# Kernel tuning notes

Measured on AMD Instinct MI355X. Metric: run time of the kernel, lower is better.

Reference implementation:

```python
import jax, jax.numpy as jnp
from jax import lax
import numpy as np

D_MODEL = 2048
BATCH = 1
SEQ = 8192
DEPTH = 4

GRID_W = 64
CTX_LEN = 256
EPS = 1e-6
N_MOD = 6
N_BRANCH = 4
BRANCH_W = D_MODEL // 4
A_HEADS = 8
A_KV_HEADS = 2
A_HEAD_DIM = BRANCH_W // A_HEADS
A_WINDOW = 128
A_BLOCK = 128
ROPE_THETA = 10000.0
B_HEADS = 8
B_HEAD_DIM = BRANCH_W // B_HEADS
NB_ROWS = 8
NB_COLS = 16
C_WIDTH = BRANCH_W
C_BLOCKS = 4
C_BLOCK_W = C_WIDTH // C_BLOCKS
C_CONV = 4
C_POW = 8.0
D_WIDTH = BRANCH_W
D_CONV = 3
FFN_HIDDEN = -(-(8 * D_MODEL) // (3 * 256)) * 256
COL_SIZES = (A_HEADS * A_HEAD_DIM, A_KV_HEADS * A_HEAD_DIM, A_KV_HEADS * A_HEAD_DIM,
             BRANCH_W, BRANCH_W, BRANCH_W,
             C_WIDTH, C_WIDTH,
             D_WIDTH, D_WIDTH, D_WIDTH,
             N_BRANCH * D_MODEL)
IN_COLS = sum(COL_SIZES)


F32 = jnp.float32


def _rmsnorm(x, g):
    x32 = x.astype(F32)
    y = x32 * lax.rsqrt(jnp.mean(x32 * x32, axis=-1, keepdims=True) + EPS)
    return y.astype(x.dtype) * g


def _modulate(xn, shift, scale):
    return xn * (1 + scale) + shift


def _split_cols(z):
    return jnp.split(z, np.cumsum(COL_SIZES)[:-1].tolist(), axis=-1)


def _heads(z, n, d):
    return z.reshape(z.shape[0], z.shape[1], n, d)


def _rope_1d(x, pos):
    half = x.shape[-1] // 2
    freqs = ROPE_THETA ** (-jnp.arange(half, dtype=F32) / half)
    ang = pos.astype(F32)[:, None] * freqs[None, :]
    cos = jnp.cos(ang)[None, :, None, :]
    sin = jnp.sin(ang)[None, :, None, :]
    x32 = x.astype(F32)
    x1, x2 = x32[..., :half], x32[..., half:]
    return jnp.concatenate([x1 * cos - x2 * sin, x1 * sin + x2 * cos], axis=-1).astype(x.dtype)


def _rope_2d(x, row, col):
    d = x.shape[-1] // 2
    return jnp.concatenate([_rope_1d(x[..., :d], row), _rope_1d(x[..., d:], col)], axis=-1)


def _dwconv(x, w, left):
    K, T = w.shape[0], x.shape[1]
    xp = jnp.pad(x, ((0, 0), (left, K - 1 - left), (0, 0)))
    out = xp[:, 0:T] * w[0]
    for j in range(1, K):
        out = out + xp[:, j:j + T] * w[j]
    return out


def _window_gqa(q, k, v, qc, kc, vc, sink, with_ctx):
    bsz, seq = q.shape[0], q.shape[1]
    nb = seq // A_BLOCK
    grp = A_HEADS // A_KV_HEADS
    scale = A_HEAD_DIM ** -0.5
    qb = q.reshape(bsz, nb, A_BLOCK, A_KV_HEADS, grp, A_HEAD_DIM)

    def band(t):
        tp = jnp.pad(t, ((0, 0), (A_BLOCK, A_BLOCK), (0, 0), (0, 0)))
        tp = tp.reshape(bsz, nb + 2, A_BLOCK, A_KV_HEADS, A_HEAD_DIM)
        return jnp.concatenate([tp[:, :-2], tp[:, 1:-1], tp[:, 2:]], axis=2)

    kb, vb = band(k), band(v)
    qpos = jnp.arange(seq).reshape(nb, A_BLOCK)
    kpos = (jnp.arange(nb) * A_BLOCK - A_BLOCK)[:, None] + jnp.arange(3 * A_BLOCK)[None, :]
    mask = ((jnp.abs(qpos[:, :, None] - kpos[:, None, :]) <= A_WINDOW)
            & (kpos >= 0)[:, None, :] & (kpos < seq)[:, None, :])
    s_loc = jnp.einsum('bnqhgd,bnkhd->bnhgqk', qb, kb).astype(F32) * scale
    s_loc = jnp.where(mask[None, :, None, None], s_loc, -jnp.inf)
    s_ctx = jnp.einsum('bnqhgd,blhd->bnhgql', qb, kc).astype(F32) * scale
    sink_g = sink.astype(F32).reshape(A_KV_HEADS, grp)
    s_sink = jnp.broadcast_to(sink_g[None, None, :, :, None, None], s_loc.shape[:-1] + (1,))
    p = jax.nn.softmax(jnp.concatenate([s_loc, s_ctx, s_sink], axis=-1), axis=-1).astype(v.dtype)
    nk, nc = 3 * A_BLOCK, kc.shape[1]
    o = (jnp.einsum('bnhgqk,bnkhd->bnqhgd', p[..., :nk], vb)
         + jnp.einsum('bnhgql,blhd->bnqhgd', p[..., nk:nk + nc], vc))
    o = o.reshape(bsz, seq, A_HEADS * A_HEAD_DIM)
    if not with_ctx:
        return o, None
    L = qc.shape[1]
    qcg = qc.reshape(bsz, L, A_KV_HEADS, grp, A_HEAD_DIM)
    sc = jnp.einsum('blhgd,bmhd->bhglm', qcg, kc).astype(F32) * scale
    sc_sink = jnp.broadcast_to(sink_g[None, :, :, None, None], sc.shape[:-1] + (1,))
    pc = jax.nn.softmax(jnp.concatenate([sc, sc_sink], axis=-1), axis=-1).astype(vc.dtype)
    oc = jnp.einsum('bhglm,bmhd->blhgd', pc[..., :L], vc).reshape(bsz, L, A_HEADS * A_HEAD_DIM)
    return o, oc


def _neighbourhood_attn(q, k, v, qc, kc, vc, rel_bias, with_ctx):
    bsz, seq = q.shape[0], q.shape[1]
    rows = seq // GRID_W
    wr = min(NB_ROWS, rows)
    scale = B_HEAD_DIM ** -0.5
    r = jnp.arange(rows)
    row_idx = jnp.clip(r - wr // 2, 0, rows - wr)[:, None] + jnp.arange(wr)[None, :]
    cq = jnp.arange(GRID_W)
    cstart = jnp.clip(cq - NB_COLS // 2, 0, GRID_W - NB_COLS)
    col_ok = (cq[None, :] >= cstart[:, None]) & (cq[None, :] < cstart[:, None] + NB_COLS)
    dr = row_idx - r[:, None] + NB_ROWS - 1
    dc = jnp.clip(cq[None, :] - cq[:, None] + NB_COLS - 1, 0, 2 * NB_COLS - 2)
    bias = rel_bias.astype(F32)[:, dr[:, None, :, None], dc[None, :, None, :]]
    q5 = q.reshape(bsz, rows, GRID_W, B_HEADS, B_HEAD_DIM)

    def gather_rows(t):
        return t.reshape(bsz, rows, GRID_W, B_HEADS, B_HEAD_DIM)[:, row_idx]

    k6, v6 = gather_rows(k), gather_rows(v)
    s_loc = jnp.einsum('brqhd,brikhd->bhrqik', q5, k6).astype(F32) * scale + bias[None]
    s_loc = jnp.where(col_ok[:, None, :], s_loc, -jnp.inf).reshape(bsz, B_HEADS, rows, GRID_W, wr * GRID_W)
    s_ctx = jnp.einsum('brqhd,blhd->bhrql', q5, kc).astype(F32) * scale
    p = jax.nn.softmax(jnp.concatenate([s_loc, s_ctx], axis=-1), axis=-1).astype(v.dtype)
    nk = wr * GRID_W
    p_loc = p[..., :nk].reshape(bsz, B_HEADS, rows, GRID_W, wr, GRID_W)
    o = (jnp.einsum('bhrqik,brikhd->brqhd', p_loc, v6)
         + jnp.einsum('bhrql,blhd->brqhd', p[..., nk:], vc))
    o = o.reshape(bsz, seq, B_HEADS * B_HEAD_DIM)
    if not with_ctx:
        return o, None
    L = qc.shape[1]
    sc = jnp.einsum('blhd,bmhd->bhlm', qc, kc).astype(F32) * scale
    pc = jax.nn.softmax(sc, axis=-1).astype(vc.dtype)
    oc = jnp.einsum('bhlm,bmhd->blhd', pc, vc).reshape(bsz, L, B_HEADS * B_HEAD_DIM)
    return o, oc


def _rglru_gates(u, w_a, b_a, w_x, b_x, lam):
    bsz, T, _ = u.shape
    u32 = u.astype(F32)
    ub = u32.reshape(bsz, T, C_BLOCKS, C_BLOCK_W)
    r = jax.nn.sigmoid(jnp.einsum('btnc,ncd->btnd', ub, w_a.astype(F32)).reshape(bsz, T, C_WIDTH) + b_a.astype(F32))
    i = jax.nn.sigmoid(jnp.einsum('btnc,ncd->btnd', ub, w_x.astype(F32)).reshape(bsz, T, C_WIDTH) + b_x.astype(F32))
    log_a = -C_POW * r * jax.nn.softplus(-lam.astype(F32))
    return jnp.exp(log_a), jnp.sqrt(-jnp.expm1(2.0 * log_a)) * (i * u32)


def _linear_scan(a, b, h0, reverse):
    def combine(e1, e2):
        return e1[0] * e2[0], e2[0] * e1[1] + e2[1]
    acum, bcum = lax.associative_scan(combine, (a, b), axis=1, reverse=reverse)
    return acum * h0[:, None, :] + bcum


def _rglru_bidir(xr, xrc, conv_w, conv_b, w_a, b_a, w_x, b_x, lam, with_ctx):
    u = _dwconv(xr, conv_w, C_CONV // 2) + conv_b
    uc = _dwconv(xrc, conv_w, C_CONV // 2) + conv_b
    lat, ctxs = [], []
    for d in range(2):
        rev = d == 1
        ac, bc = _rglru_gates(uc, w_a[d], b_a[d], w_x[d], b_x[d], lam[d])
        sc = _linear_scan(ac, bc, jnp.zeros_like(bc[:, 0]), rev)
        h0 = sc[:, 0] if rev else sc[:, -1]
        a, b = _rglru_gates(u, w_a[d], b_a[d], w_x[d], b_x[d], lam[d])
        lat.append(_linear_scan(a, b, h0, rev))
        ctxs.append(sc)
    h_lat = (lat[0] + lat[1]).astype(xr.dtype)
    h_ctx = (ctxs[0] + ctxs[1]).astype(xrc.dtype) if with_ctx else None
    return h_lat, h_ctx


def _merge(branches, gate_logits, b_gate, w_branch, w_out):
    g = jax.nn.sigmoid(gate_logits.reshape(gate_logits.shape[:-1] + (N_BRANCH, D_MODEL)) + b_gate)
    merged = g[..., 0, :] * (branches[0] @ w_branch[0])
    for k in range(1, N_BRANCH):
        merged = merged + g[..., k, :] * (branches[k] @ w_branch[k])
    return merged @ w_out


def _token_mixers(h, hc, row, col, w_in, b_gate, a_sink, nb_bias, c_conv_w, c_conv_b,
                  c_w_a, c_b_a, c_w_x, c_b_x, c_lam, d_conv_w, w_branch, w_out, with_ctx):
    qa, ka, va, qb, kb, vb, xr, gr, xd, bd, cd, gt = _split_cols(h @ w_in)
    qac, kac, vac, qbc, kbc, vbc, xrc, grc, xdc, bdc, cdc, gtc = _split_cols(hc @ w_in)
    ya, yac = _window_gqa(_rope_2d(_heads(qa, A_HEADS, A_HEAD_DIM), row, col),
                          _rope_2d(_heads(ka, A_KV_HEADS, A_HEAD_DIM), row, col),
                          _heads(va, A_KV_HEADS, A_HEAD_DIM),
                          _heads(qac, A_HEADS, A_HEAD_DIM), _heads(kac, A_KV_HEADS, A_HEAD_DIM),
                          _heads(vac, A_KV_HEADS, A_HEAD_DIM), a_sink, with_ctx)
    yb, ybc = _neighbourhood_attn(_heads(qb, B_HEADS, B_HEAD_DIM), _heads(kb, B_HEADS, B_HEAD_DIM),
                                  _heads(vb, B_HEADS, B_HEAD_DIM), _heads(qbc, B_HEADS, B_HEAD_DIM),
                                  _heads(kbc, B_HEADS, B_HEAD_DIM), _heads(vbc, B_HEADS, B_HEAD_DIM),
                                  nb_bias, with_ctx)
    hr, hrc = _rglru_bidir(xr, xrc, c_conv_w, c_conv_b, c_w_a, c_b_a, c_w_x, c_b_x, c_lam, with_ctx)
    yr = hr * jax.nn.gelu(gr)
    yd = bd * _dwconv(cd * xd, d_conv_w, D_CONV // 2)
    y = _merge([ya, yb, yr, yd], gt, b_gate, w_branch, w_out)
    if not with_ctx:
        return y, None
    yrc = hrc * jax.nn.gelu(grc)
    ydc = bdc * _dwconv(cdc * xdc, d_conv_w, D_CONV // 2)
    yc = _merge([yac, ybc, yrc, ydc], gtc, b_gate, w_branch, w_out)
    return y, yc


def _swiglu(h, w_ffn_in, w_ffn_out):
    g, u = jnp.split(h @ w_ffn_in, 2, axis=-1)
    return (jax.nn.silu(g) * u) @ w_ffn_out


def setup_inputs(seed: int = 0) -> dict:
    key = jax.random.key(seed)
    ks = jax.random.split(key, 26)
    n = jax.random.normal
    D = D_MODEL
    lam_u = jax.random.uniform(ks[16], (DEPTH, 2, C_WIDTH), F32, 0.9, 0.999)
    lam_s = lam_u ** (1.0 / C_POW)
    return {
        "x": n(ks[0], (BATCH, SEQ, D), F32),
        "c": n(ks[1], (BATCH, D), F32),
# ... rest of the reference not shown
```

## Files before the change

kernel.hip:

```cpp
#include <hip/hip_runtime.h>
#include <cstdio>
#include <cstdint>
namespace pg8 {
#define PG8_LAS __attribute__((address_space(3)))
typedef unsigned short bf16_t;
typedef short bf16x8 __attribute__((ext_vector_type(8)));
typedef float f32x4 __attribute__((ext_vector_type(4)));
typedef unsigned u32x4 __attribute__((ext_vector_type(4)));
constexpr int BM = 256, BK = 64, HALF = 128, HTB = HALF * BK * 2  , STAGE_BYTES = 8 * HTB, NXCD = 8, WGM = 8;

__host__ __device__ __forceinline__ int lds_byte(int r, int c) { const int st = (r >> 4) * 2 + (c >> 5), rr = r & 15, cc = c & 31, ob = rr * 64 + cc * 2; return st * 1024 + (ob ^ (((ob >> 9) & 1) << 5)); }
__host__ __device__ __forceinline__ void stage_rc(int b, int& R, int& C) { const int st = b / 1024, sb = b % 1024, swz = sb ^ (((sb >> 9) & 1) << 5); R = (st >> 1) * 16 + swz / 64; C = (st & 1) * 32 + (swz % 64) / 2; }
__host__ __device__ __forceinline__ int perm32(int rho) { const int n = rho >> 4, i = rho & 15; return 8 * (i >> 2) + 4 * n + (i & 3); }

struct Unit { int pm, pn; };
struct Gemm { const bf16_t* A; const bf16_t* Bt; int M, N, K; };

struct StaticOrder {
    int nM, nN, nwg, G, c;
    __host__ __device__ void init(int M, int N, int G_, int c_) { nM = M / BM; nN = N / BM; nwg = nM * nN; G = G_; c = c_; }
    __host__ __device__ bool next(int i, Unit& u) const {
        const long L = (long)i * G + c; if (L >= nwg) return false;
        int wgid = (int)L; { const int q = nwg / NXCD, r = nwg % NXCD, xcd = wgid % NXCD, off = wgid / NXCD; wgid = (xcd < r ? xcd * (q + 1) : r * (q + 1) + (xcd - r) * q) + off; }
        const int nig = WGM * nN, gid = wgid / nig, fm = gid * WGM, gsz = (nM - fm) < WGM ? (nM - fm) : WGM;
        u.pm = fm + ((wgid % nig) % gsz); u.pn = (wgid % nig) / gsz; return true;
    }
    __device__ __forceinline__ void a_ready(const Unit&) const {}
    __device__ __forceinline__ void done(const Unit&) const {}
};
typedef float f32x2 __attribute__((ext_vector_type(2)));
typedef __bf16 bf16x2_t __attribute__((ext_vector_type(2)));
__device__ __forceinline__ unsigned cvt_pk_bf16(float lo, float hi) { f32x2 v = {lo, hi}; bf16x2_t b = __builtin_convertvector(v, bf16x2_t); return __builtin_bit_cast(unsigned, b); }
__device__ __forceinline__ float sigmoidf_fast(float x) { return __builtin_amdgcn_rcpf(1.0f + __expf(-x)); }
__device__ __forceinline__ float bf2f(unsigned short b) { return __uint_as_float(((unsigned)b) << 16); }

struct EpiIn {
    static constexpr bool PERM = true, AFTER_DRAIN = false, HAS_MID = false;
    bf16_t* Z; bf16_t* G; const float* bgate; const float* ropec; const float* ropes;
    __device__ __forceinline__ void operator()(const f32x4 (&acc)[2][2][4][2], const Unit& u, int wr, int wc, int fr, int fq) const {
        const int row0 = u.pm * BM + wr * 64 + fr;
        if (u.pn >= 19) {
            const int col0 = (u.pn - 19) * BM + wc * 32 + 8 * fq;
            f32x4 bv[2][2];
#pragma unroll
            for (int bj = 0; bj < 2; ++bj)
#pragma unroll
                for (int n = 0; n < 2; ++n) bv[bj][n] = *(const f32x4*)(bgate + col0 + bj * HALF + 4 * n);
#pragma unroll
            for (int ai = 0; ai < 2; ++ai)
#pragma unroll
                for (int m = 0; m < 4; ++m) { bf16_t* rowp = G + (size_t)(row0 + ai * HALF + m * 16) * 8192 + col0;
#pragma unroll
                    for (int bj = 0; bj < 2; ++bj) { const f32x4 v0 = acc[ai][bj][m][0] + bv[bj][0], v1 = acc[ai][bj][m][1] + bv[bj][1];
                        u32x4 w; w.x = cvt_pk_bf16(sigmoidf_fast(v0[0]), sigmoidf_fast(v0[1])); w.y = cvt_pk_bf16(sigmoidf_fast(v0[2]), sigmoidf_fast(v0[3]));
                        w.z = cvt_pk_bf16(sigmoidf_fast(v1[0]), sigmoidf_fast(v1[1])); w.w = cvt_pk_bf16(sigmoidf_fast(v1[2]), sigmoidf_fast(v1[3]));
                        *(u32x4*)(rowp + bj * HALF) = w; } }
        } else {
            const int colt = u.pn * BM, col0 = colt + wc * 32 + 8 * fq;
// ... 69 lines not shown
        for (int bj = 0; bj < 2; ++bj)
#pragma unroll
            for (int n = 0; n < 2; ++n) gv[bj][n] = *(const f32x4*)(gate + col0 + bj * HALF + n * 16);
#pragma unroll
        for (int ai = 0; ai < 2; ++ai)
#pragma unroll
            for (int m = 0; m < 4; ++m) { float* rowp = X + (size_t)(row0 + ai * HALF + m * 16) * 2048 + col0;
#pragma unroll
                for (int bj = 0; bj < 2; ++bj)
#pragma unroll
                    for (int n = 0; n < 2; ++n) { f32x4* q = (f32x4*)(rowp + bj * HALF + n * 16); *q = *q + gv[bj][n] * acc[ai][bj][m][n]; }
                if (m & 1) asm volatile("" ::: "memory"); }
    }
};

struct EpiSwiglu {
    static constexpr bool PERM = true, AFTER_DRAIN = false, HAS_MID = false;
    bf16_t* O;
    __device__ __forceinline__ void operator()(const f32x4 (&acc)[2][2][4][2], const Unit& u, int wr, int wc, int fr, int fq) const {
        const int row0 = u.pm * BM + wr * 64 + fr, col0 = u.pn * HALF + wc * 32 + 8 * fq;
#pragma unroll
        for (int ai = 0; ai < 2; ++ai)
#pragma unroll
            for (int m = 0; m < 4; ++m) { bf16_t* op = O + (size_t)(row0 + ai * HALF + m * 16) * 5632 + col0; float o[8];
#pragma unroll
                for (int n = 0; n < 2; ++n)
#pragma unroll
                    for (int e = 0; e < 4; ++e) { const float g = acc[ai][0][m][n][e], uu = acc[ai][1][m][n][e]; o[4 * n + e] = g * sigmoidf_fast(g) * uu; }
                u32x4 w; w.x = cvt_pk_bf16(o[0], o[1]); w.y = cvt_pk_bf16(o[2], o[3]); w.z = cvt_pk_bf16(o[4], o[5]); w.w = cvt_pk_bf16(o[6], o[7]);
                *(u32x4*)op = w; }
    }
};

template <class Epi, class Sched, bool ALIGN_EPI = false, bool SP2 = false>
__device__ __forceinline__ void gemm_phase(PG8_LAS unsigned char* lds, const Gemm g, const Sched& S, const Epi& E) {
    int tid_ = threadIdx.x; asm volatile("" : "+v"(tid_));
    const int tid = tid_, wid = __builtin_amdgcn_readfirstlane(tid >> 6), lane = tid & 63, wr = wid >> 2, wc = wid & 3, fr = lane & 15, fq = lane >> 4;
    const int K = g.K, nt = K / BK;
    unsigned voffA[2], voffB[2];
#pragma unroll
    for (int i = 0; i < 2; ++i) { int R, C; stage_rc(tid * 16 + i * 8192, R, C); const int Rb = Epi::PERM ? ((R & ~31) + perm32(R & 31)) : R;
        voffA[i] = (unsigned)(R * K + C) * 2u; voffB[i] = (unsigned)(Rb * K + C) * 2u; }
    const size_t kstep = (size_t)(BK * 2);
    const size_t hstep = (size_t)HALF * K * 2;
    const size_t tstep = 2 * hstep;
    const unsigned ldsw = (unsigned)wid * 1024u;
    const int aoff = lds_byte(wr * 64 + fr, fq * 8), boff = lds_byte(wc * 32 + fr, fq * 8);
#define PG8_SA(b, h) (((b) * 2 + (h)) * HTB)
#define PG8_SB(b, h) ((4 + (b) * 2 + (h)) * HTB)
#define PG8_STAGE(bufoff, gbase, voff) do { _Pragma("unroll") for (int _i = 0; _i < 2; ++_i) \
        __builtin_amdgcn_global_load_lds((const unsigned*)((const char*)(gbase) + (voff)[_i]), (PG8_LAS unsigned*)(lds + (bufoff) + ldsw + _i * 8192), 16, 0, 0); } while (0)
#define PG8_LDA(dst, b, h) do { _Pragma("unroll") for (int m = 0; m < 4; ++m) _Pragma("unroll") for (int k = 0; k < 2; ++k) dst[m][k] = *(const PG8_LAS bf16x8*)(lds + PG8_SA(b, h) + aoff + m * 2048 + k * 1024); } while (0)
#define PG8_LDB(dst, b, h) do { _Pragma("unroll") for (int n = 0; n < 2; ++n) _Pragma("unroll") for (int k = 0; k < 2; ++k) dst[n][k] = *(const PG8_LAS bf16x8*)(lds + PG8_SB(b, h) + boff + n * 2048 + k * 1024); } while (0)
#define PG8_MMA(ai, bj, At, Bt) do { __builtin_amdgcn_s_setprio(1); _Pragma("unroll") for (int m = 0; m < 4; ++m) _Pragma("unroll") for (int n = 0; n < 2; ++n) _Pragma("unroll") for (int k = 0; k < 2; ++k) \
        acc[ai][bj][m][n] = __builtin_amdgcn_mfma_f32_16x16x32_bf16(Bt[n][k], At[m][k], acc[ai][bj][m][n], 0, 0, 0); __builtin_amdgcn_s_setprio(0); } while (0)
#define PG8_WAIT_V(n) asm volatile("s_waitcnt vmcnt(" #n ")" ::: "memory")
#define PG8_WAIT_L(n) asm volatile("s_waitcnt lgkmcnt(" #n ")" ::: "memory")
#define PG8_BAR __builtin_amdgcn_s_barrier()
#define PG8_SCHED __builtin_amdgcn_sched_barrier(0)
    Unit cur, nxt; int ui = 0;
    if (!S.next(0, cur)) return;
    f32x4 acc[2][2][4][2];
#pragma unroll
    for (int a = 0; a < 2; ++a)
#pragma unroll
        for (int b = 0; b < 2; ++b)
#pragma unroll
            for (int m = 0; m < 4; ++m)
#pragma unroll
                for (int n = 0; n < 2; ++n) acc[a][b][m][n] = (f32x4){0.f, 0.f, 0.f, 0.f};
    bf16x8 At[4][2], B0[2][2], B1[2][2];
    const char* cA = (const char*)g.A + (size_t)cur.pm * tstep; const char* cB = (const char*)g.Bt + (size_t)cur.pn * tstep;
    S.a_ready(cur);
    if constexpr (SP2) {
        PG8_STAGE(PG8_SB(0, 0), cB, voffB); PG8_STAGE(PG8_SB(0, 1), cB + hstep, voffB); PG8_STAGE(PG8_SA(0, 0), cA, voffA); PG8_STAGE(PG8_SA(0, 1), cA + hstep, voffA);
        if (wr == 1) PG8_BAR;
        PG8_WAIT_V(2); PG8_BAR;
        PG8_STAGE(PG8_SB(1, 0), cB + kstep, voffB); PG8_STAGE(PG8_SA(1, 0), cA + kstep, voffA); PG8_STAGE(PG8_SB(1, 1), cB + hstep + kstep, voffB);
        PG8_WAIT_V(6); PG8_BAR;
    } else {
        PG8_STAGE(PG8_SB(0, 0), cB, voffB); PG8_STAGE(PG8_SA(0, 0), cA, voffA); PG8_STAGE(PG8_SB(0, 1), cB + hstep, voffB); PG8_STAGE(PG8_SA(0, 1), cA + hstep, voffA);
        if (wr == 1) PG8_BAR;
        PG8_WAIT_V(4); PG8_BAR;
        PG8_STAGE(PG8_SB(1, 0), cB + kstep, voffB); PG8_STAGE(PG8_SA(1, 0), cA + kstep, voffA); PG8_STAGE(PG8_SB(1, 1), cB + hstep + kstep, voffB);
        PG8_WAIT_V(6); PG8_BAR;
    }
    for (;;) {
        const bool has_next = S.next(ui + 1, nxt);
        const char* nA = has_next ? (const char*)g.A + (size_t)nxt.pm * tstep : cA; const char* nB = has_next ? (const char*)g.Bt + (size_t)nxt.pn * tstep : cB;
        for (int t = 0; t < nt; t += 2) {
            const bool last = (t == nt - 2);
            const char* a1 = cA + (size_t)(t + 1) * kstep;
            const char* a2 = last ? nA : cA + (size_t)(t + 2) * kstep; const char* b2 = last ? nB : cB + (size_t)(t + 2) * kstep;
            const char* a3 = a2 + kstep; const char* b3 = b2 + kstep;
            if (last && has_next) S.a_ready(nxt);
            if constexpr (SP2) {
            PG8_LDB(B0, 0, 0); PG8_LDB(B1, 0, 1); PG8_SCHED; PG8_LDA(At, 0, 0); PG8_STAGE(PG8_SA(1, 1), a1 + hstep, voffA);
            PG8_WAIT_V(8); PG8_WAIT_L(0); PG8_BAR; PG8_MMA(0, 0, At, B0); PG8_MMA(0, 1, At, B1); PG8_BAR; PG8_SCHED;
            PG8_LDA(At, 0, 1); PG8_STAGE(PG8_SB(0, 0), b2, voffB); PG8_STAGE(PG8_SB(0, 1), b2 + hstep, voffB); PG8_STAGE(PG8_SA(0, 0), a2, voffA);
            PG8_WAIT_V(8); PG8_WAIT_L(0); PG8_BAR; PG8_MMA(1, 0, At, B0); PG8_MMA(1, 1, At, B1); PG8_BAR; PG8_SCHED;
            PG8_LDB(B0, 1, 0); PG8_LDB(B1, 1, 1); PG8_SCHED; PG8_LDA(At, 1, 0); PG8_STAGE(PG8_SA(0, 1), a2 + hstep, voffA);
            PG8_WAIT_V(8); PG8_WAIT_L(0); PG8_BAR; PG8_MMA(0, 0, At, B0); PG8_MMA(0, 1, At, B1); PG8_BAR; PG8_SCHED;
            PG8_LDA(At, 1, 1); PG8_STAGE(PG8_SB(1, 0), b3, voffB); PG8_STAGE(PG8_SB(1, 1), b3 + hstep, voffB); PG8_STAGE(PG8_SA(1, 0), a3, voffA);
            PG8_WAIT_V(8); PG8_WAIT_L(0); PG8_BAR; PG8_MMA(1, 0, At, B0); PG8_MMA(1, 1, At, B1); PG8_BAR; PG8_SCHED;
            } else {
            PG8_LDB(B0, 0, 0); PG8_SCHED; PG8_LDA(At, 0, 0); PG8_STAGE(PG8_SA(1, 1), a1 + hstep, voffA);
            PG8_WAIT_L(8); PG8_BAR; PG8_WAIT_L(0); PG8_MMA(0, 0, At, B0); PG8_BAR; PG8_SCHED;
            PG8_LDB(B1, 0, 1); PG8_STAGE(PG8_SB(0, 0), b2, voffB);
            PG8_BAR; PG8_WAIT_L(0); PG8_MMA(0, 1, At, B1); PG8_BAR;
            PG8_LDA(At, 0, 1); PG8_STAGE(PG8_SA(0, 0), a2, voffA);
            PG8_BAR; PG8_WAIT_L(0); PG8_MMA(1, 0, At, B0); PG8_BAR; PG8_SCHED;
            PG8_STAGE(PG8_SB(0, 1), b2 + hstep, voffB);
            PG8_WAIT_V(6); PG8_BAR; PG8_MMA(1, 1, At, B1); PG8_BAR;
            PG8_LDB(B0, 1, 0); PG8_SCHED; PG8_LDA(At, 1, 0); PG8_STAGE(PG8_SA(0, 1), a2 + hstep, voffA);
            PG8_WAIT_L(8); PG8_BAR; PG8_WAIT_L(0); PG8_MMA(0, 0, At, B0); PG8_BAR; PG8_SCHED;
            PG8_LDB(B1, 1, 1); PG8_STAGE(PG8_SB(1, 0), b3, voffB);
            PG8_BAR; PG8_WAIT_L(0); PG8_MMA(0, 1, At, B1); PG8_BAR;
            PG8_LDA(At, 1, 1); PG8_STAGE(PG8_SA(1, 0), a3, voffA);
            PG8_BAR; PG8_WAIT_L(0); PG8_MMA(1, 0, At, B0); PG8_BAR; PG8_SCHED;
            PG8_STAGE(PG8_SB(1, 1), b3 + hstep, voffB);
            PG8_WAIT_V(6); PG8_BAR; PG8_MMA(1, 1, At, B1); PG8_BAR;
            }
// ... 27 lines not shown
#undef PG8_WAIT_L
#undef PG8_BAR
#undef PG8_SCHED
}
}

constexpr int NWAVES = 8;
constexpr int DM = 2048, SEQ = 8192, CTXL = 256, MT = SEQ + CTXL, DEPTH = 4, GRIDW = 64;
constexpr int INC = 13056, ZC = 4864, GC = 8192, BW = 512, FHID = 5632, F2 = 2 * FHID, NMOD = 6 * DM;
constexpr int ZC_QA = 0, ZC_KA = 512, ZC_VA = 640, ZC_QB = 768, ZC_KB = 1280, ZC_VB = 1792, ZC_XR = 2304, ZC_GR = 2816, ZC_XD = 3328, ZC_BD = 3840, ZC_CD = 4352;
constexpr float EPS = 1e-6f, LOG2E = 1.4426950408889634f;
constexpr int NPL = 9;
constexpr int N_PHASES = 2 + DEPTH * NPL;
#ifndef MK_ONE_LAUNCH
#define MK_ONE_LAUNCH 1
#endif
constexpr size_t MiB = 1u << 20;
constexpr size_t WS_CTL = 0, CTL_ZERO_BYTES = 1 * MiB;
constexpr size_t WS_MOD = 1 * MiB;
constexpr size_t WS_ROPE = 2 * MiB;
constexpr size_t WS_GW = 3 * MiB;
constexpr size_t WS_XC = 5 * MiB;
constexpr size_t WS_PS = 7 * MiB;
constexpr size_t WS_AB = 16 * MiB;
constexpr size_t WS_H = 88 * MiB;
constexpr size_t WS_Z = 124 * MiB;
constexpr size_t WS_G = 204 * MiB;
constexpr size_t WS_BR = 336 * MiB;
constexpr size_t WS_MG = 372 * MiB;
constexpr size_t WS_FH = 408 * MiB;
constexpr size_t WS_W = 512 * MiB;
constexpr size_t WL_IN = 0, WL_BR = 51 * MiB, WL_OUT = 59 * MiB, WL_F1 = 67 * MiB, WL_F2 = 111 * MiB, WL_STRIDE = 133 * MiB;
constexpr size_t WS_END = WS_W + DEPTH * WL_STRIDE;
static_assert((size_t)INC * DM * 2 <= WL_BR && (size_t)DM * DM * 2 <= WL_OUT - WL_BR && (size_t)F2 * DM * 2 <= WL_F2 - WL_F1 && (size_t)DM * FHID * 2 <= WL_STRIDE - WL_F2, "weight map");
static_assert(WS_AB + (size_t)4 * MT * 512 * 4 <= WS_H && WS_H + (size_t)MT * DM * 2 <= WS_Z && WS_Z + (size_t)MT * ZC * 2 <= WS_G && WS_G + (size_t)MT * GC * 2 <= WS_BR && WS_FH + (size_t)MT * FHID * 2 <= WS_W, "d_ws map");
constexpr int CW_BAR = 4096;
constexpr int RING_BYTES = 131072;
constexpr int LDSCTL_OFF = RING_BYTES, MISC_OFF = LDSCTL_OFF + 320;
constexpr int LDS_BYTES = 147456;

#define GAS __attribute__((address_space(1)))
#define LAS __attribute__((address_space(3)))
typedef unsigned short bf16;
typedef unsigned v4u __attribute__((ext_vector_type(4)));
typedef unsigned v2u __attribute__((ext_vector_type(2)));
typedef float f32x4 __attribute__((ext_vector_type(4)));
typedef float f32x16 __attribute__((ext_vector_type(16)));
typedef short bf16x8 __attribute__((ext_vector_type(8)));
typedef short s16x4 __attribute__((ext_vector_type(4)));
typedef GAS unsigned gu32;
#define RLX_AGENT __ATOMIC_RELAXED, __HIP_MEMORY_SCOPE_AGENT
#define LDS_WAIT() asm volatile("s_waitcnt lgkmcnt(0)" ::: "memory")
__device__ __forceinline__ unsigned f2bf(float f) { unsigned u = __builtin_bit_cast(unsigned, f); return (u + 0x7fffu + ((u >> 16) & 1u)) >> 16; }
__device__ __forceinline__ unsigned pk2(float lo, float hi) { return f2bf(lo) | (f2bf(hi) << 16); }
__device__ __forceinline__ float bflo(unsigned w) { return __uint_as_float(w << 16); }
__device__ __forceinline__ float bfhi(unsigned w) { return __uint_as_float(w & 0xffff0000u); }
__device__ __forceinline__ float bf1(bf16 b) { return __uint_as_float(((unsigned)b) << 16); }
__device__ __forceinline__ float sigm(float x) { return __builtin_amdgcn_rcpf(1.0f + __expf(-x)); }

#define XB_TMO      128
#define XB_XCNT(j)  (256  + 64 * (j))
#define XB_XSUB(j)  (1280 + 64 * (j))
#define XB_XGEN(j)  (2304 + 64 * (j))
#define XB_TOP      3328
#define XB_TOPGEN   3392
#define XCD_BAR_WORDS 3456
// ... 135 lines not shown
        constexpr int I_IN = (DM / 64) * (INC / 32), I_BR = 4 * (BW / 64) * (DM / 32), I_OUT = (DM / 64) * (DM / 32), I_F1 = (DM / 64) * (F2 / 32), I_F2 = (FHID / 64) * (DM / 32);
        constexpr int PER_L = I_IN + I_BR + I_OUT + I_F1 + I_F2, I_GW = 64 * 8;
        constexpr int NITEMS = DEPTH * PER_L + I_GW;
        for (int it = gw; it < NITEMS; it += NGW) {
            if (it >= DEPTH * PER_L) {
                const int r = it - DEPTH * PER_L, mi = r >> 3, sub = r & 7, kb = sub >> 2, nb = sub & 3;
                const int blk = mi & 3, map = (mi >> 2) & 1, ld = mi >> 3;
                const float* W = (map ? F.ka->in[I_CWX] : F.ka->in[I_CWA]) + (size_t)(ld * 4 + blk) * 16384;
                bf16* dst = (bf16*)(F.ws + WS_GW) + (size_t)mi * 16384 + (size_t)(32 * nb) * 128 + 64 * kb;
                transpose_item(W, 128, 64 * kb, 32 * nb, dst, 128, scr, F.lane);
                continue;
            }
            const int l = it / PER_L; int r = it % PER_L;
            unsigned char* wl = F.ws + WS_W + (size_t)l * WL_STRIDE;
            if (r < I_IN) { const int nblk = INC / 32, kb = r / nblk, nb = r % nblk;
                transpose_item(F.ka->in[I_WIN] + (size_t)l * DM * INC, INC, 64 * kb, 32 * nb, (bf16*)(wl + WL_IN) + (size_t)(32 * nb) * DM + 64 * kb, DM, scr, F.lane); continue; }
            r -= I_IN;
            if (r < I_BR) { const int per = (BW / 64) * (DM / 32), k = r / per, rr = r % per, nblk = DM / 32, kb = rr / nblk, nb = rr % nblk;
                transpose_item(F.ka->in[I_WBR] + (size_t)(l * 4 + k) * BW * DM, DM, 64 * kb, 32 * nb, (bf16*)(wl + WL_BR) + (size_t)(32 * nb) * DM + k * BW + 64 * kb, DM, scr, F.lane); continue; }
            r -= I_BR;
            if (r < I_OUT) { const int nblk = DM / 32, kb = r / nblk, nb = r % nblk;
                transpose_item(F.ka->in[I_WOUT] + (size_t)l * DM * DM, DM, 64 * kb, 32 * nb, (bf16*)(wl + WL_OUT) + (size_t)(32 * nb) * DM + 64 * kb, DM, scr, F.lane); continue; }
            r -= I_OUT;
            if (r < I_F1) { const int nblk = F2 / 32, kb = r / nblk, nb = r % nblk; const int n0 = 32 * nb;
                const int j = n0 < FHID ? n0 : n0 - FHID; const int drow = (j >> 7) * 256 + (n0 < FHID ? 0 : 128) + (j & 127);
                transpose_item(F.ka->in[I_WF1] + (size_t)l * DM * F2, F2, 64 * kb, n0, (bf16*)(wl + WL_F1) + (size_t)drow * DM + 64 * kb, DM, scr, F.lane); continue; }
            r -= I_F1;
            { const int nblk = DM / 32, kb = r / nblk, nb = r % nblk;
                transpose_item(F.ka->in[I_WF2] + (size_t)l * FHID * DM, DM, 64 * kb, 32 * nb, (bf16*)(wl + WL_F2) + (size_t)(32 * nb) * FHID + 64 * kb, FHID, scr, F.lane); }
        }
    }
}

__device__ __forceinline__ void norm_phase(Frame& F, int l, int which, int nrows) {
    const int gw = blockIdx.x * NWAVES + F.wave, NGW = F.G * NWAVES;
    const float* gain = (which ? F.ka->in[I_NORM2] : F.ka->in[I_NORM1]) + l * DM;
    bf16* H = (bf16*)(F.ws + WS_H);
    for (int m = gw; m < nrows; m += NGW) {
        const bool lat = m < SEQ;
        const float* xrow = lat ? F.out + (size_t)m * DM : (const float*)(F.ws + WS_XC) + (size_t)(m - SEQ) * DM;
        const float* mod = (const float*)(F.ws + WS_MOD) + (size_t)(l * 2 + (lat ? 0 : 1)) * NMOD + (which ? 3 * DM : 0);
        f32x4 v[8]; float ss = 0.f;
#pragma unroll
        for (int j = 0; j < 8; ++j) { v[j] = *(const f32x4*)(xrow + 4 * F.lane + 256 * j); ss += (v[j][0] * v[j][0] + v[j][1] * v[j][1]) + (v[j][2] * v[j][2] + v[j][3] * v[j][3]); }
        const float rstd = 1.0f / sqrtf(wave_sum(ss) * (1.0f / DM) + EPS);
#pragma unroll
        for (int j = 0; j < 8; ++j) { const int c = 4 * F.lane + 256 * j;
            const f32x4 g = *(const f32x4*)(gain + c), sh = *(const f32x4*)(mod + c), scl = *(const f32x4*)(mod + DM + c);
            const f32x4 o = (v[j] * rstd * g) * (1.0f + scl) + sh;
            v2u w; w.x = pk2(o[0], o[1]); w.y = pk2(o[2], o[3]);
            *(v2u*)(H + (size_t)m * DM + c) = w; }
    }
}
__device__ __forceinline__ void final_norm_phase(Frame& F) {
    const int gw = blockIdx.x * NWAVES + F.wave, NGW = F.G * NWAVES;
    const float* gain = F.ka->in[I_FNORM];
    for (int m = gw; m < SEQ; m += NGW) {
        float* xrow = F.out + (size_t)m * DM;
        f32x4 v[8]; float ss = 0.f;
#pragma unroll
        for (int j = 0; j < 8; ++j) { v[j] = *(const f32x4*)(xrow + 4 * F.lane + 256 * j); ss += (v[j][0] * v[j][0] + v[j][1] * v[j][1]) + (v[j][2] * v[j][2] + v[j][3] * v[j][3]); }
        const float rstd = 1.0f / sqrtf(wave_sum(ss) * (1.0f / DM) + EPS);
#pragma unroll
        for (int j = 0; j < 8; ++j) { const int c = 4 * F.lane + 256 * j; const f32x4 g = *(const f32x4*)(gain + c); *(f32x4*)(xrow + c) = (v[j] * rstd) * g; }
    }
}

#define MFMA32(a, b, c) __builtin_amdgcn_mfma_f32_32x32x16_bf16((a), (b), (c), 0, 0, 0)
__device__ __forceinline__ int crow(int reg, int h) { return (reg & 3) + 8 * (reg >> 2) + 4 * h; }
typedef short v4i16_t __attribute__((ext_vector_type(4)));
__device__ __forceinline__ s16x4 tr_read(LAS unsigned char* p) { return __builtin_bit_cast(s16x4, __builtin_amdgcn_ds_read_tr16_b64_v4i16((LAS v4i16_t*)p)); }
__device__ __forceinline__ unsigned cvtpk(float lo, float hi) { return pg8::cvt_pk_bf16(lo, hi); }

constexpr int VPITCH = 144;
constexpr int ATT_WAVE_LDS = 32 * VPITCH + 1920;
constexpr float ATT_SCALE = 0.125f;
constexpr float NEG_BIG = -1.0e30f;
// ... 229 lines not shown
    const float* Abk = AB + ((size_t)2 * MT + row_c) * 512 + ch; const float* Bbk = AB + ((size_t)3 * MT + row_c) * 512 + ch;
#pragma unroll 8
    for (int t = 0; t < 64; ++t) { hf = Af[(size_t)t * 512] * hf + Bf[(size_t)t * 512]; HF[t * 512 + ch] = hf; }
#pragma unroll 8
    for (int t = 63; t >= 0; --t) { hb = Abk[(size_t)t * 512] * hb + Bbk[(size_t)t * 512];
        const float gr = bf1(Z[(size_t)(row_c + t) * ZC + ZC_GR + ch]);
        BR[(size_t)(row_c + t) * DM + 1024 + ch] = (bf16)f2bf((HF[t * 512 + ch] + hb) * gelu_tanh(gr)); }
}

__global__ void __launch_bounds__(NWAVES * 64, 2) mk_fwd(Args args) {
    extern __shared__ __attribute__((aligned(16))) unsigned char lds[];
    Frame F;
    F.lds = (LAS unsigned char*)lds;
    F.MISC = (volatile LAS unsigned*)(F.lds + MISC_OFF);
    F.tid = threadIdx.x; F.lane = F.tid & 63; F.wave = __builtin_amdgcn_readfirstlane(F.tid >> 6);
    F.G = gridDim.x;
    F.ka = (const KAS Args*)__builtin_amdgcn_kernarg_segment_ptr();
    F.out = args.out; F.ws = args.ws;
    F.ctl = (gu32*)(F.ws + WS_CTL);
    for (int u = F.tid; u < (LDS_BYTES - LDSCTL_OFF) / 4; u += NWAVES * 64) ((LAS unsigned*)(F.lds + LDSCTL_OFF))[u] = 0u;
    __syncthreads();
#if MK_ONE_LAUNCH
    XcdBarrier bar = xcd_barrier_post((unsigned*)(F.ctl + CW_BAR), F.MISC + 8);
#define GRID_BAR() xcd_barrier(bar)
#else
#define GRID_BAR() do { } while (0)
#endif
    const int lo = args.ph_lo, hi = args.ph_hi;
#define IN(k) (lo <= (k) && (k) < hi)
#ifndef PHMASK
#define PHMASK 0x7ff
#endif
#define PHON(b) (((PHMASK) >> (b)) & 1)
#define FRESH() do { int t_ = threadIdx.x; asm volatile("" : "+v"(t_)); F.tid = t_; F.lane = t_ & 63; } while (0)
#define SEAM(k) do { if (IN(k) && IN((k) + 1)) GRID_BAR(); } while (0)

    if (PHON(0) && IN(0)) { FRESH(); p0_prologue(F); }
    SEAM(0);

    for (int l = 0; l < DEPTH; ++l) {
        const int pb = 1 + l * NPL;
        const bool last = (l == DEPTH - 1);
        const int Mg = last ? SEQ : MT;
        unsigned char* wl = F.ws + WS_W + (size_t)l * WL_STRIDE;
        const float* modl = (const float*)(F.ws + WS_MOD) + (size_t)(l * 2) * NMOD; const float* modc = modl + NMOD;

        if (PHON(1) && IN(pb + 0)) { FRESH(); norm_phase(F, l, 0, MT); }
        SEAM(pb + 0);

        if (PHON(2) && IN(pb + 1)) {
            pg8::Gemm g{(const pg8::bf16_t*)(F.ws + WS_H), (const pg8::bf16_t*)(wl + WL_IN), MT, INC, DM}; pg8::StaticOrder S; S.init(MT, INC, F.G, (int)blockIdx.x);
            pg8::EpiIn E{(pg8::bf16_t*)(F.ws + WS_Z), (pg8::bf16_t*)(F.ws + WS_G), F.ka->in[I_BGATE] + (size_t)l * GC, (const float*)(F.ws + WS_ROPE), (const float*)(F.ws + WS_ROPE) + 2048};
            pg8::gemm_phase<pg8::EpiIn, pg8::StaticOrder, true, true>(F.lds, g, S, E);
        }
        SEAM(pb + 1);

        if (PHON(3) && IN(pb + 2)) {
            FRESH(); __syncthreads();
#ifndef MIXMASK
#define MIXMASK 15
#endif
            if (MIXMASK & 1) for (int c = blockIdx.x; c < 132; c += F.G) scan_gate_item(F, l, c);
            FRESH();
            __syncthreads();
            const int nqt = last ? 256 : 264, nitems = 2 * nqt * 8;
            const int gw = blockIdx.x * NWAVES + F.wave, NGW = F.G * NWAVES;
            LAS unsigned char* wlds = F.lds + F.wave * ATT_WAVE_LDS;
            for (int it = gw; it < nitems; it += NGW) { const bool isb = it >= nqt * 8; if ((MIXMASK & 2) && !isb) attn_item(F, l, it, nqt, wlds); if ((MIXMASK & 4) && isb) attn_item(F, l, it, nqt, wlds); }
            FRESH(); if (MIXMASK & 8) dconv_phase(F, l, last ? SEQ : MT);
        }
        SEAM(pb + 2);

        if (PHON(4) && IN(pb + 3)) {
            FRESH(); __syncthreads();
            const int nch = last ? 128 : 132;
            for (int c = blockIdx.x; c < nch; c += F.G) { scan_final_item(F, c); __syncthreads(); }
        }
        SEAM(pb + 3);

        if (PHON(5) && IN(pb + 4)) {
            __syncthreads();
            pg8::Gemm g{(const pg8::bf16_t*)(F.ws + WS_BR), (const pg8::bf16_t*)(wl + WL_BR), Mg, DM, DM}; pg8::StaticOrder S; S.init(Mg, DM, F.G, (int)blockIdx.x);
            pg8::EpiMerge E{(const pg8::bf16_t*)(F.ws + WS_G), (pg8::bf16_t*)(F.ws + WS_MG)};
            pg8::gemm_phase<pg8::EpiMerge, pg8::StaticOrder, true, true>(F.lds, g, S, E);
        }
        SEAM(pb + 4);

        if (PHON(6) && IN(pb + 5)) {
            pg8::Gemm g{(const pg8::bf16_t*)(F.ws + WS_MG), (const pg8::bf16_t*)(wl + WL_OUT), Mg, DM, DM}; pg8::StaticOrder S; S.init(Mg, DM, F.G, (int)blockIdx.x);
            pg8::EpiResid E{F.out, (float*)(F.ws + WS_XC), modl + 2 * DM, modc + 2 * DM};
            pg8::gemm_phase<pg8::EpiResid, pg8::StaticOrder, true, true>(F.lds, g, S, E);
        }
        SEAM(pb + 5);

        if (PHON(7) && IN(pb + 6)) { FRESH(); norm_phase(F, l, 1, Mg); }
        SEAM(pb + 6);

        if (PHON(8) && IN(pb + 7)) {
            pg8::Gemm g{(const pg8::bf16_t*)(F.ws + WS_H), (const pg8::bf16_t*)(wl + WL_F1), Mg, F2, DM}; pg8::StaticOrder S; S.init(Mg, F2, F.G, (int)blockIdx.x);
            pg8::EpiSwiglu E{(pg8::bf16_t*)(F.ws + WS_FH)};
            pg8::gemm_phase<pg8::EpiSwiglu, pg8::StaticOrder, true, true>(F.lds, g, S, E);
        }
        SEAM(pb + 7);

        if (PHON(9) && IN(pb + 8)) {
            pg8::Gemm g{(const pg8::bf16_t*)(F.ws + WS_FH), (const pg8::bf16_t*)(wl + WL_F2), Mg, DM, FHID}; pg8::StaticOrder S; S.init(Mg, DM, F.G, (int)blockIdx.x);
            pg8::EpiResid E{F.out, (float*)(F.ws + WS_XC), modl + 5 * DM, modc + 5 * DM};
            pg8::gemm_phase<pg8::EpiResid, pg8::StaticOrder, true, true>(F.lds, g, S, E);
        }
        SEAM(pb + 8);
    }

    if (PHON(10) && IN(N_PHASES - 1)) { FRESH(); final_norm_phase(F); }
#undef IN
#undef SEAM
}

extern "C" void kernel_launch(void* const* d_in, const int* in_sizes, int n_in, void* d_out, int out_size, void* d_ws, size_t ws_size, hipStream_t stream) {
    static int grid = 0;
    if (grid == 0) {
        if (n_in != 25 || out_size != SEQ * DM || ws_size < WS_END) { fprintf(stderr, "kernel_launch: unexpected problem (n_in %d, out %d, ws %zu, need %zu)\n", n_in, out_size, ws_size, (size_t)WS_END); grid = -1; return; }
        int dev = 0, cus = 0, per_cu = 0;
        if (hipGetDevice(&dev) != hipSuccess || hipDeviceGetAttribute(&cus, hipDeviceAttributeMultiprocessorCount, dev) != hipSuccess) { grid = -1; return; }
        if (hipFuncSetAttribute((const void*)mk_fwd, hipFuncAttributeMaxDynamicSharedMemorySize, LDS_BYTES) != hipSuccess) { fprintf(stderr, "kernel_launch: hipFuncSetAttribute failed\n"); grid = -1; return; }
        if (hipOccupancyMaxActiveBlocksPerMultiprocessor(&per_cu, (const void*)mk_fwd, NWAVES * 64, LDS_BYTES) != hipSuccess || per_cu < 1) fprintf(stderr, "kernel_launch: occupancy query reports %d\n", per_cu);
        (void)hipGetLastError();
        grid = cus;
    }
    if (grid < 0) return;
    (void)hipMemsetAsync((char*)d_ws + WS_CTL, 0, CTL_ZERO_BYTES, stream);
    Args a{};
    for (int i = 0; i < 25; ++i) a.in[i] = (const float*)d_in[i];
    a.out = (float*)d_out; a.ws = (unsigned char*)d_ws;
#if MK_ONE_LAUNCH
    a.ph_lo = 0; a.ph_hi = N_PHASES;
    hipLaunchKernelGGL(mk_fwd, dim3(grid), dim3(NWAVES * 64), LDS_BYTES, stream, a);
#else
    for (int p = 0; p < N_PHASES; ++p) { a.ph_lo = p; a.ph_hi = p + 1; hipLaunchKernelGGL(mk_fwd, dim3(grid), dim3(NWAVES * 64), LDS_BYTES, stream, a); }
#endif
}
```

Baseline: 6.842 ms.

## Split-K the context-row tail of output and FFN-down GEMMs into fp32 slabs

The out-projection and FFN-down GEMMs now cover only the latent rows with full tiles. The 256 context rows are computed as a separate split-K GEMM that writes fp32 partial slabs. The following norm phase reduces those slabs, applies the gated residual and writes the context stream back. This spreads the small context tile across many workgroups so it no longer leaves a tail wave, at the cost of extra slab traffic and a deferred residual. It also adds a REPMASK phase-repeat debug facility and a larger workspace requirement.

```diff
diff --git a/kernel.hip b/kernel.hip
--- a/kernel.hip
+++ b/kernel.hip
@@ -13,8 +13,8 @@
 __host__ __device__ __forceinline__ void stage_rc(int b, int& R, int& C) { const int st = b / 1024, sb = b % 1024, swz = sb ^ (((sb >> 9) & 1) << 5); R = (st >> 1) * 16 + swz / 64; C = (st & 1) * 32 + (swz % 64) / 2; }
 __host__ __device__ __forceinline__ int perm32(int rho) { const int n = rho >> 4, i = rho & 15; return 8 * (i >> 2) + 4 * n + (i & 3); }
 
-struct Unit { int pm, pn; };
-struct Gemm { const bf16_t* A; const bf16_t* Bt; int M, N, K; };
+struct Unit { int pm, pn, ko; };
+struct Gemm { const bf16_t* A; const bf16_t* Bt; int M, N, K, ld; };
 
 struct StaticOrder {
     int nM, nN, nwg, G, c;
@@ -23,7 +23,7 @@
         const long L = (long)i * G + c; if (L >= nwg) return false;
         int wgid = (int)L; { const int q = nwg / NXCD, r = nwg % NXCD, xcd = wgid % NXCD, off = wgid / NXCD; wgid = (xcd < r ? xcd * (q + 1) : r * (q + 1) + (xcd - r) * q) + off; }
         const int nig = WGM * nN, gid = wgid / nig, fm = gid * WGM, gsz = (nM - fm) < WGM ? (nM - fm) : WGM;
-        u.pm = fm + ((wgid % nig) % gsz); u.pn = (wgid % nig) / gsz; return true;
+        u.pm = fm + ((wgid % nig) % gsz); u.pn = (wgid % nig) / gsz; u.ko = 0; return true;
     }
     __device__ __forceinline__ void a_ready(const Unit&) const {}
     __device__ __forceinline__ void done(const Unit&) const {}
@@ -159,11 +159,34 @@
     }
 };
 
+
+struct SplitKOrder {
+    int pm, nN, S, ksub, G, c;
+    __host__ __device__ bool next(int i, Unit& u) const { const int L = i * G + (G - 1 - c); if (L >= nN * S) return false; u.pm = pm; u.pn = L % nN; u.ko = (L / nN) * ksub; return true; }
+    __device__ __forceinline__ void a_ready(const Unit&) const {}
+    __device__ __forceinline__ void done(const Unit&) const {}
+};
+struct EpiSlab {
+    static constexpr bool PERM = false, AFTER_DRAIN = false, HAS_MID = false;
+    float* slab; int ksub;
+    __device__ __forceinline__ void operator()(const f32x4 (&acc)[2][2][4][2], const Unit& u, int wr, int wc, int fr, int fq) const {
+        const int row0 = wr * 64 + fr, col0 = u.pn * BM + wc * 32 + 4 * fq;
+        float* base = slab + (size_t)(u.ko / ksub) * 256 * 2048;
+#pragma unroll
+        for (int ai = 0; ai < 2; ++ai)
+#pragma unroll
+            for (int m = 0; m < 4; ++m) { float* rowp = base + (size_t)(row0 + ai * HALF + m * 16) * 2048 + col0;
+#pragma unroll
+                for (int bj = 0; bj < 2; ++bj)
+#pragma unroll
+                    for (int n = 0; n < 2; ++n) *(f32x4*)(rowp + bj * HALF + n * 16) = acc[ai][bj][m][n]; }
+    }
+};
 template <class Epi, class Sched, bool ALIGN_EPI = false, bool SP2 = false>
 __device__ __forceinline__ void gemm_phase(PG8_LAS unsigned char* lds, const Gemm g, const Sched& S, const Epi& E) {
     int tid_ = threadIdx.x; asm volatile("" : "+v"(tid_));
     const int tid = tid_, wid = __builtin_amdgcn_readfirstlane(tid >> 6), lane = tid & 63, wr = wid >> 2, wc = wid & 3, fr = lane & 15, fq = lane >> 4;
-    const int K = g.K, nt = K / BK;
+    const int K = g.ld, nt = g.K / BK;
     unsigned voffA[2], voffB[2];
 #pragma unroll
     for (int i = 0; i < 2; ++i) { int R, C; stage_rc(tid * 16 + i * 8192, R, C); const int Rb = Epi::PERM ? ((R & ~31) + perm32(R & 31)) : R;
@@ -197,7 +220,7 @@
 #pragma unroll
                 for (int n = 0; n < 2; ++n) acc[a][b][m][n] = (f32x4){0.f, 0.f, 0.f, 0.f};
     bf16x8 At[4][2], B0[2][2], B1[2][2];
-    const char* cA = (const char*)g.A + (size_t)cur.pm * tstep; const char* cB = (const char*)g.Bt + (size_t)cur.pn * tstep;
+    const char* cA = (const char*)g.A + (size_t)cur.pm * tstep + (size_t)cur.ko * 2; const char* cB = (const char*)g.Bt + (size_t)cur.pn * tstep + (size_t)cur.ko * 2;
     S.a_ready(cur);
     if constexpr (SP2) {
         PG8_STAGE(PG8_SB(0, 0), cB, voffB); PG8_STAGE(PG8_SB(0, 1), cB + hstep, voffB); PG8_STAGE(PG8_SA(0, 0), cA, voffA); PG8_STAGE(PG8_SA(0, 1), cA + hstep, voffA);
@@ -214,7 +237,7 @@
     }
     for (;;) {
         const bool has_next = S.next(ui + 1, nxt);
-        const char* nA = has_next ? (const char*)g.A + (size_t)nxt.pm * tstep : cA; const char* nB = has_next ? (const char*)g.Bt + (size_t)nxt.pn * tstep : cB;
+        const char* nA = has_next ? (const char*)g.A + (size_t)nxt.pm * tstep + (size_t)nxt.ko * 2 : cA; const char* nB = has_next ? (const char*)g.Bt + (size_t)nxt.pn * tstep + (size_t)nxt.ko * 2 : cB;
         for (int t = 0; t < nt; t += 2) {
             const bool last = (t == nt - 2);
             const char* a1 = cA + (size_t)(t + 1) * kstep;
@@ -308,6 +331,8 @@
 constexpr size_t WS_W = 512 * MiB;
 constexpr size_t WL_IN = 0, WL_BR = 51 * MiB, WL_OUT = 59 * MiB, WL_F1 = 67 * MiB, WL_F2 = 111 * MiB, WL_STRIDE = 133 * MiB;
 constexpr size_t WS_END = WS_W + DEPTH * WL_STRIDE;
+constexpr size_t WS_SLAB = WS_END + 80 * MiB;
+constexpr size_t WS_NEED = WS_SLAB + 24 * MiB;
 static_assert((size_t)INC * DM * 2 <= WL_BR && (size_t)DM * DM * 2 <= WL_OUT - WL_BR && (size_t)F2 * DM * 2 <= WL_F2 - WL_F1 && (size_t)DM * FHID * 2 <= WL_STRIDE - WL_F2, "weight map");
 static_assert(WS_AB + (size_t)4 * MT * 512 * 4 <= WS_H && WS_H + (size_t)MT * DM * 2 <= WS_Z && WS_Z + (size_t)MT * ZC * 2 <= WS_G && WS_G + (size_t)MT * GC * 2 <= WS_BR && WS_FH + (size_t)MT * FHID * 2 <= WS_W, "d_ws map");
 constexpr int CW_BAR = 4096;
@@ -509,7 +534,7 @@
     }
 }
 
-__device__ __forceinline__ void norm_phase(Frame& F, int l, int which, int nrows) {
+template <int NS> __device__ __forceinline__ void norm_phase(Frame& F, int l, int which, int nrows, bool pend, const float* pgate) {
     const int gw = blockIdx.x * NWAVES + F.wave, NGW = F.G * NWAVES;
     const float* gain = (which ? F.ka->in[I_NORM2] : F.ka->in[I_NORM1]) + l * DM;
     bf16* H = (bf16*)(F.ws + WS_H);
@@ -519,7 +544,21 @@
         const float* mod = (const float*)(F.ws + WS_MOD) + (size_t)(l * 2 + (lat ? 0 : 1)) * NMOD + (which ? 3 * DM : 0);
         f32x4 v[8]; float ss = 0.f;
 #pragma unroll
-        for (int j = 0; j < 8; ++j) { v[j] = *(const f32x4*)(xrow + 4 * F.lane + 256 * j); ss += (v[j][0] * v[j][0] + v[j][1] * v[j][1]) + (v[j][2] * v[j][2] + v[j][3] * v[j][3]); }
+        for (int j = 0; j < 8; ++j) v[j] = *(const f32x4*)(xrow + 4 * F.lane + 256 * j);
+        if (!lat && pend) {
+            const float* sp = (const float*)(F.ws + WS_SLAB) + (size_t)(m - SEQ) * DM + 4 * F.lane;
+#pragma unroll
+            for (int j = 0; j < 8; ++j) { f32x4 t[NS];
+#pragma unroll
+                for (int s = 0; s < NS; ++s) t[s] = *(const f32x4*)(sp + (size_t)s * CTXL * DM + 256 * j);
+                f32x4 a = t[0];
+#pragma unroll
+                for (int s = 1; s < NS; ++s) a += t[s];
+                v[j] += *(const f32x4*)(pgate + 4 * F.lane + 256 * j) * a;
+                *(f32x4*)((float*)(F.ws + WS_XC) + (size_t)(m - SEQ) * DM + 4 * F.lane + 256 * j) = v[j]; }
+        }
+#pragma unroll
+        for (int j = 0; j < 8; ++j) ss += (v[j][0] * v[j][0] + v[j][1] * v[j][1]) + (v[j][2] * v[j][2] + v[j][3] * v[j][3]);
         const float rstd = 1.0f / sqrtf(wave_sum(ss) * (1.0f / DM) + EPS);
 #pragma unroll
         for (int j = 0; j < 8; ++j) { const int c = 4 * F.lane + 256 * j;
@@ -815,10 +854,14 @@
 #define PHMASK 0x7ff
 #endif
 #define PHON(b) (((PHMASK) >> (b)) & 1)
+#ifndef REPMASK
+#define REPMASK 0
+#endif
+#define REPS(b) ((((REPMASK) >> (b)) & 1) ? 2 : 1)
 #define FRESH() do { int t_ = threadIdx.x; asm volatile("" : "+v"(t_)); F.tid = t_; F.lane = t_ & 63; } while (0)
 #define SEAM(k) do { if (IN(k) && IN((k) + 1)) GRID_BAR(); } while (0)
 
-    if (PHON(0) && IN(0)) { FRESH(); p0_prologue(F); }
+    for (int rep_ = 0; rep_ < REPS(0); ++rep_) { if (rep_) GRID_BAR(); if (PHON(0) && IN(0)) { FRESH(); p0_prologue(F); } }
     SEAM(0);
 
     for (int l = 0; l < DEPTH; ++l) {
@@ -828,16 +871,21 @@
         unsigned char* wl = F.ws + WS_W + (size_t)l * WL_STRIDE;
         const float* modl = (const float*)(F.ws + WS_MOD) + (size_t)(l * 2) * NMOD; const float* modc = modl + NMOD;
 
-        if (PHON(1) && IN(pb + 0)) { FRESH(); norm_phase(F, l, 0, MT); }
+        for (int rep_ = 0; rep_ < REPS(1); ++rep_) { if (rep_) GRID_BAR();
+        if (PHON(1) && IN(pb + 0)) { FRESH(); norm_phase<11>(F, l, 0, MT, rep_ == 0 && l > 0, modc - 2 * NMOD + 5 * DM); }
+        }
         SEAM(pb + 0);
 
+        for (int rep_ = 0; rep_ < REPS(2); ++rep_) { if (rep_) GRID_BAR();
         if (PHON(2) && IN(pb + 1)) {
-            pg8::Gemm g{(const pg8::bf16_t*)(F.ws + WS_H), (const pg8::bf16_t*)(wl + WL_IN), MT, INC, DM}; pg8::StaticOrder S; S.init(MT, INC, F.G, (int)blockIdx.x);
+            pg8::Gemm g{(const pg8::bf16_t*)(F.ws + WS_H), (const pg8::bf16_t*)(wl + WL_IN), MT, INC, DM, DM}; pg8::StaticOrder S; S.init(MT, INC, F.G, (int)blockIdx.x);
             pg8::EpiIn E{(pg8::bf16_t*)(F.ws + WS_Z), (pg8::bf16_t*)(F.ws + WS_G), F.ka->in[I_BGATE] + (size_t)l * GC, (const float*)(F.ws + WS_ROPE), (const float*)(F.ws + WS_ROPE) + 2048};
             pg8::gemm_phase<pg8::EpiIn, pg8::StaticOrder, true, true>(F.lds, g, S, E);
         }
+        }
         SEAM(pb + 1);
 
+        for (int rep_ = 0; rep_ < REPS(3); ++rep_) { if (rep_) GRID_BAR();
         if (PHON(3) && IN(pb + 2)) {
             FRESH(); __syncthreads();
 #ifndef MIXMASK
@@ -852,44 +900,67 @@
             for (int it = gw; it < nitems; it += NGW) { const bool isb = it >= nqt * 8; if ((MIXMASK & 2) && !isb) attn_item(F, l, it, nqt, wlds); if ((MIXMASK & 4) && isb) attn_item(F, l, it, nqt, wlds); }
             FRESH(); if (MIXMASK & 8) dconv_phase(F, l, last ? SEQ : MT);
         }
+        }
         SEAM(pb + 2);
 
+        for (int rep_ = 0; rep_ < REPS(4); ++rep_) { if (rep_) GRID_BAR();
         if (PHON(4) && IN(pb + 3)) {
             FRESH(); __syncthreads();
             const int nch = last ? 128 : 132;
             for (int c = blockIdx.x; c < nch; c += F.G) { scan_final_item(F, c); __syncthreads(); }
         }
+        }
         SEAM(pb + 3);
 
+        for (int rep_ = 0; rep_ < REPS(5); ++rep_) { if (rep_) GRID_BAR();
         if (PHON(5) && IN(pb + 4)) {
             __syncthreads();
-            pg8::Gemm g{(const pg8::bf16_t*)(F.ws + WS_BR), (const pg8::bf16_t*)(wl + WL_BR), Mg, DM, DM}; pg8::StaticOrder S; S.init(Mg, DM, F.G, (int)blockIdx.x);
+            pg8::Gemm g{(const pg8::bf16_t*)(F.ws + WS_BR), (const pg8::bf16_t*)(wl + WL_BR), Mg, DM, DM, DM}; pg8::StaticOrder S; S.init(Mg, DM, F.G, (int)blockIdx.x);
             pg8::EpiMerge E{(const pg8::bf16_t*)(F.ws + WS_G), (pg8::bf16_t*)(F.ws + WS_MG)};
             pg8::gemm_phase<pg8::EpiMerge, pg8::StaticOrder, true, true>(F.lds, g, S, E);
         }
+        }
         SEAM(pb + 4);
 
+        for (int rep_ = 0; rep_ < REPS(6); ++rep_) { if (rep_) GRID_BAR();
         if (PHON(6) && IN(pb + 5)) {
-            pg8::Gemm g{(const pg8::bf16_t*)(F.ws + WS_MG), (const pg8::bf16_t*)(wl + WL_OUT), Mg, DM, DM}; pg8::StaticOrder S; S.init(Mg, DM, F.G, (int)blockIdx.x);
-            pg8::EpiResid E{F.out, (float*)(F.ws + WS_XC), modl + 2 * DM, modc + 2 * DM};
+            pg8::Gemm g{(const pg8::bf16_t*)(F.ws + WS_MG), (const pg8::bf16_t*)(wl + WL_OUT), SEQ, DM, DM, DM}; pg8::StaticOrder S; S.init(SEQ, DM, F.G, (int)blockIdx.x);
+            pg8::EpiResid E{rep_ ? (float*)(F.ws + WS_END) : F.out, rep_ ? (float*)(F.ws + WS_END) + (size_t)SEQ * DM : (float*)(F.ws + WS_XC), modl + 2 * DM, modc + 2 * DM};
             pg8::gemm_phase<pg8::EpiResid, pg8::StaticOrder, true, true>(F.lds, g, S, E);
+            if (!last) {
+                pg8::Gemm gc{(const pg8::bf16_t*)(F.ws + WS_MG), (const pg8::bf16_t*)(wl + WL_OUT), MT, DM, 256, DM}; pg8::SplitKOrder SC{32, DM / 256, 8, 256, F.G, (int)blockIdx.x};
+                pg8::EpiSlab EC{(float*)(F.ws + WS_SLAB), 256};
+                pg8::gemm_phase<pg8::EpiSlab, pg8::SplitKOrder, true, true>(F.lds, gc, SC, EC);
+            }
+        }
         }
         SEAM(pb + 5);
 
-        if (PHON(7) && IN(pb + 6)) { FRESH(); norm_phase(F, l, 1, Mg); }
+        for (int rep_ = 0; rep_ < REPS(7); ++rep_) { if (rep_) GRID_BAR();
+        if (PHON(7) && IN(pb + 6)) { FRESH(); norm_phase<8>(F, l, 1, Mg, rep_ == 0 && !last, modc + 2 * DM); }
+        }
         SEAM(pb + 6);
 
+        for (int rep_ = 0; rep_ < REPS(8); ++rep_) { if (rep_) GRID_BAR();
         if (PHON(8) && IN(pb + 7)) {
-            pg8::Gemm g{(const pg8::bf16_t*)(F.ws + WS_H), (const pg8::bf16_t*)(wl + WL_F1), Mg, F2, DM}; pg8::StaticOrder S; S.init(Mg, F2, F.G, (int)blockIdx.x);
+            pg8::Gemm g{(const pg8::bf16_t*)(F.ws + WS_H), (const pg8::bf16_t*)(wl + WL_F1), Mg, F2, DM, DM}; pg8::StaticOrder S; S.init(Mg, F2, F.G, (int)blockIdx.x);
             pg8::EpiSwiglu E{(pg8::bf16_t*)(F.ws + WS_FH)};
             pg8::gemm_phase<pg8::EpiSwiglu, pg8::StaticOrder, true, true>(F.lds, g, S, E);
         }
+        }
         SEAM(pb + 7);
 
+        for (int rep_ = 0; rep_ < REPS(9); ++rep_) { if (rep_) GRID_BAR();
         if (PHON(9) && IN(pb + 8)) {
-            pg8::Gemm g{(const pg8::bf16_t*)(F.ws + WS_FH), (const pg8::bf16_t*)(wl + WL_F2), Mg, DM, FHID}; pg8::StaticOrder S; S.init(Mg, DM, F.G, (int)blockIdx.x);
-            pg8::EpiResid E{F.out, (float*)(F.ws + WS_XC), modl + 5 * DM, modc + 5 * DM};
+            pg8::Gemm g{(const pg8::bf16_t*)(F.ws + WS_FH), (const pg8::bf16_t*)(wl + WL_F2), SEQ, DM, FHID, FHID}; pg8::StaticOrder S; S.init(SEQ, DM, F.G, (int)blockIdx.x);
+            pg8::EpiResid E{rep_ ? (float*)(F.ws + WS_END) : F.out, rep_ ? (float*)(F.ws + WS_END) + (size_t)SEQ * DM : (float*)(F.ws + WS_XC), modl + 5 * DM, modc + 5 * DM};
             pg8::gemm_phase<pg8::EpiResid, pg8::StaticOrder, true, true>(F.lds, g, S, E);
+            if (!last) {
+                pg8::Gemm gc{(const pg8::bf16_t*)(F.ws + WS_FH), (const pg8::bf16_t*)(wl + WL_F2), MT, DM, 512, FHID}; pg8::SplitKOrder SC{32, DM / 256, 11, 512, F.G, (int)blockIdx.x};
+                pg8::EpiSlab EC{(float*)(F.ws + WS_SLAB), 512};
+                pg8::gemm_phase<pg8::EpiSlab, pg8::SplitKOrder, true, true>(F.lds, gc, SC, EC);
+            }
+        }
         }
         SEAM(pb + 8);
     }
@@ -902,7 +973,7 @@
 extern "C" void kernel_launch(void* const* d_in, const int* in_sizes, int n_in, void* d_out, int out_size, void* d_ws, size_t ws_size, hipStream_t stream) {
     static int grid = 0;
     if (grid == 0) {
-        if (n_in != 25 || out_size != SEQ * DM || ws_size < WS_END) { fprintf(stderr, "kernel_launch: unexpected problem (n_in %d, out %d, ws %zu, need %zu)\n", n_in, out_size, ws_size, (size_t)WS_END); grid = -1; return; }
+        if (n_in != 25 || out_size != SEQ * DM || ws_size < WS_NEED) { fprintf(stderr, "kernel_launch: unexpected problem (n_in %d, out %d, ws %zu, need %zu)\n", n_in, out_size, ws_size, (size_t)WS_NEED); grid = -1; return; }
         int dev = 0, cus = 0, per_cu = 0;
         if (hipGetDevice(&dev) != hipSuccess || hipDeviceGetAttribute(&cus, hipDeviceAttributeMultiprocessorCount, dev) != hipSuccess) { grid = -1; return; }
         if (hipFuncSetAttribute((const void*)mk_fwd, hipFuncAttributeMaxDynamicSharedMemorySize, LDS_BYTES) != hipSuccess) { fprintf(stderr, "kernel_launch: hipFuncSetAttribute failed\n"); grid = -1; return; }
```

After: 6.568 ms. 1.04x faster.
